# Kernel tuning notes

Hardware: AMD Instinct MI355X
Metric: run time of the kernel (lower is better)

The kernel has to match this reference:

```python
import jax, jax.numpy as jnp
from jax import lax
import numpy as np

D_MODEL = 1024
BATCH = 16
SEQ = 2048
DEPTH = 2
DEC_BATCH = 32
DEC_SEQ = 64

CHUNK = 64
N_EVEN = (DEPTH + 1) // 2
N_ODD = DEPTH // 2
EPS = 1e-6
A_HEADS = 16
A_KV_HEADS = 4
A_HEAD_DIM = 64
A_GROUP = A_HEADS // A_KV_HEADS
A_WIDTH = A_HEADS * A_HEAD_DIM
WINDOW = 128
WIN_CHUNKS = -(-WINDOW // CHUNK)
WIN_ROWS = WIN_CHUNKS * CHUNK
B_HEADS = 4
B_DK = 128
B_DV = 256
B_WIDTH = B_HEADS * B_DV
B_LOWRANK = 16
B_GATE_NORM = 16.0
C_WIDTH = 1536
C_BLOCKS = 8
C_BLOCK = C_WIDTH // C_BLOCKS
CONV_W = 4
LRU_C = 8.0
MIX_EVEN = A_WIDTH + B_WIDTH
SPLIT_EVEN = (A_WIDTH, A_KV_HEADS * A_HEAD_DIM, A_KV_HEADS * A_HEAD_DIM,
              B_HEADS * B_DK, B_HEADS * B_DK, B_WIDTH, B_LOWRANK, MIX_EVEN)
IN_EVEN = sum(SPLIT_EVEN)
IN_ODD = 2 * C_WIDTH


def _rmsnorm(x, g):
    xf = x.astype(jnp.float32)
    y = xf * lax.rsqrt(jnp.mean(xf * xf, axis=-1, keepdims=True) + EPS) * g.astype(jnp.float32)
    return y.astype(x.dtype)


def _split(z, sizes):
    offs = [int(o) for o in np.cumsum(sizes)[:-1]]
    return jnp.split(z, offs, axis=-1)


def _alibi_slopes():
    return 2.0 ** (-8.0 * jnp.arange(1, A_HEADS + 1, dtype=jnp.float32) / A_HEADS)


def _band(t):
    b, tl = t.shape[:2]
    nc = tl // CHUNK
    tp = jnp.pad(t, ((0, 0), (WIN_ROWS, 0), (0, 0), (0, 0)))
    tp = tp.reshape(b, nc + WIN_CHUNKS, CHUNK, t.shape[2], t.shape[3])
    return jnp.concatenate([tp[:, w:w + nc] for w in range(WIN_CHUNKS + 1)], axis=2)


def _sink_alibi_attention(qb, kb, vb, key_ok, sinks):
    lq, lk = qb.shape[2], kb.shape[2]
    s = jnp.einsum('bnikgd,bnjkd->bnkgij', qb, kb).astype(jnp.float32) * (A_HEAD_DIM ** -0.5)
    dist = jnp.abs(WIN_ROWS + jnp.arange(lq)[:, None] - jnp.arange(lk)[None, :]).astype(jnp.float32)
    slopes = _alibi_slopes().reshape(A_KV_HEADS, A_GROUP)
    s = s - slopes[:, :, None, None] * dist
    s = jnp.where(key_ok[None, :, None, None, None, :], s, jnp.float32(-1e30))
    sk = jnp.broadcast_to(sinks.astype(jnp.float32).reshape(A_KV_HEADS, A_GROUP)[:, :, None, None],
                          s.shape[:-1] + (1,))
    p = jax.nn.softmax(jnp.concatenate([s, sk], axis=-1), axis=-1)[..., :-1]
    o = jnp.einsum('bnkgij,bnjkd->bnikgd', p.astype(vb.dtype), vb)
    return o


def _gla(q, k, v, g, s0, blk):
    b, tl, h, dk = q.shape
    dv = v.shape[-1]
    n = tl // blk
    q = q.astype(jnp.float32).reshape(b, n, blk, h, dk)
    k = k.astype(jnp.float32).reshape(b, n, blk, h, dk)
    v = v.astype(jnp.float32).reshape(b, n, blk, h, dv)
    G = jnp.cumsum(g.reshape(b, n, blk, h, dk), axis=2)
    g_last = G[:, :, -1]
    qg = q * jnp.exp(G)
    kg = k * jnp.exp(-G)
    a = jnp.einsum('bnihd,bnjhd->bnhij', qg, kg)
    a = jnp.where(jnp.tril(jnp.ones((blk, blk), bool)), a, 0.0)
    o = jnp.einsum('bnhij,bnjhe->bnihe', a, v)
    kd = k * jnp.exp(g_last[:, :, None] - G)
    ds = jnp.einsum('bnjhd,bnjhe->bnhde', kd, v)

    def step(S, inp):
        dec, d = inp
        return jnp.exp(dec)[..., None] * S + d, S

    s_fin, s_in = lax.scan(step, s0, (jnp.moveaxis(g_last, 1, 0), jnp.moveaxis(ds, 1, 0)))
    o = o + jnp.einsum('bnihd,bnhde->bnihe', qg, jnp.moveaxis(s_in, 0, 1))
    return o.reshape(b, tl, h, dv), s_fin


def _even_layer(x, past, norm_g, w_in, w_lr, b_lr, sinks, gla_g, w_out):
    b, tl, _ = x.shape
    h = _rmsnorm(x, norm_g)
    z = h @ w_in
    aq, ak, av, bq, bk, bv, blr, gate = _split(z, SPLIT_EVEN)
    aq = aq.reshape(b, tl, A_KV_HEADS, A_GROUP, A_HEAD_DIM)
    ak = ak.reshape(b, tl, A_KV_HEADS, A_HEAD_DIM)
    av = av.reshape(b, tl, A_KV_HEADS, A_HEAD_DIM)
    if past is None:
        nc = tl // CHUNK
        qb = aq.reshape(b, nc, CHUNK, A_KV_HEADS, A_GROUP, A_HEAD_DIM)
        kb, vb = _band(ak), _band(av)
        key_pos = (jnp.arange(nc)[:, None] - WIN_CHUNKS) * CHUNK + jnp.arange(WIN_ROWS + CHUNK)[None, :]
        key_ok = key_pos >= 0
        new_k, new_v = ak[:, -WIN_ROWS:], av[:, -WIN_ROWS:]
        s0 = jnp.zeros((b, B_HEADS, B_DK, B_DV), jnp.float32)
        blk = CHUNK
    else:
        ck, cv, s0 = past
        qb = aq[:, None]
        kb = jnp.concatenate([ck.astype(ak.dtype), ak], axis=1)[:, None]
        vb = jnp.concatenate([cv.astype(av.dtype), av], axis=1)[:, None]
        key_ok = jnp.ones((1, WIN_ROWS + tl), bool)
        new_k, new_v = ak, av
        blk = tl
    ao = _sink_alibi_attention(qb, kb, vb, key_ok, sinks).reshape(b, tl, A_WIDTH)
    glog = jax.nn.log_sigmoid((blr @ w_lr + b_lr).astype(jnp.float32)) / B_GATE_NORM
    bo, s_new = _gla(bq.reshape(b, tl, B_HEADS, B_DK) * (B_DK ** -0.5),
                     bk.reshape(b, tl, B_HEADS, B_DK),
                     bv.reshape(b, tl, B_HEADS, B_DV),
                     glog.reshape(b, tl, B_HEADS, B_DK),
                     s0.astype(jnp.float32), blk)
    bo = _rmsnorm(bo, gla_g).reshape(b, tl, B_WIDTH).astype(x.dtype)
    y = jnp.concatenate([ao.astype(x.dtype), bo], axis=-1) * jax.nn.silu(gate)
    return x + y @ w_out, new_k, new_v, s_new


def _blockdiag(u, w, bias):
    b, tl = u.shape[:2]
    y = jnp.einsum('btnc,ncd->btnd', u.reshape(b, tl, C_BLOCKS, C_BLOCK), w)
    return y.reshape(b, tl, C_WIDTH) + bias


def _lin_comb(l, r):
    a1, b1 = l
    a2, b2 = r
    return a1 * a2, a2 * b1 + b2


def _odd_layer(x, hist, h0, norm_g, w_in, conv_w, conv_b, w_ra, b_ra, w_ri, b_ri, lam, w_out):
    b, tl, _ = x.shape
    h = _rmsnorm(x, norm_g)
    xb, gate = _split(h @ w_in, (C_WIDTH, C_WIDTH))
    xp = jnp.concatenate([hist.astype(xb.dtype), xb], axis=1)
    u = sum(xp[:, j:j + tl] * conv_w[j] for j in range(CONV_W)) + conv_b
    new_conv = xp[:, -(CONV_W - 1):]
    rg = jax.nn.sigmoid(_blockdiag(u, w_ra, b_ra).astype(jnp.float32))
    ig = jax.nn.sigmoid(_blockdiag(u, w_ri, b_ri).astype(jnp.float32))
    log_a = -LRU_C * rg * jax.nn.softplus(-lam.astype(jnp.float32))
    a = jnp.exp(log_a)
    bterm = jnp.sqrt(-jnp.expm1(2.0 * log_a)) * ig * u.astype(jnp.float32)
    bterm = bterm.at[:, 0].add(a[:, 0] * h0.astype(jnp.float32))
    _, hs = lax.associative_scan(_lin_comb, (a, bterm), axis=1)
    y = hs.astype(x.dtype) * jax.nn.silu(gate)
    return x + y @ w_out, new_conv, hs[:, -1]


def setup_inputs(seed: int = 0) -> dict:
    key = jax.random.key(seed)
    ks = jax.random.split(key, 32)
    f32 = jnp.float32
    nrm = lambda k, s, sc: jax.random.normal(k, s, f32) * sc
    u = jax.random.uniform(ks[26], (N_ODD, C_WIDTH), f32, 0.9, 0.999) ** (1.0 / LRU_C)
    return {
        "x_prompt": nrm(ks[0], (BATCH, SEQ, D_MODEL), 1.0),
        "x_sample": nrm(ks[1], (DEC_BATCH, DEC_SEQ, D_MODEL), 1.0),
        "cache_swa_k": nrm(ks[2], (N_EVEN, DEC_BATCH, WIN_ROWS, A_KV_HEADS, A_HEAD_DIM), 1.0),
        "cache_swa_v": nrm(ks[3], (N_EVEN, DEC_BATCH, WIN_ROWS, A_KV_HEADS, A_HEAD_DIM), 1.0),
        "state_gla": nrm(ks[4], (N_EVEN, DEC_BATCH, B_HEADS, B_DK, B_DV), 1.0),
        "cache_conv": nrm(ks[5], (N_ODD, DEC_BATCH, CONV_W - 1, C_WIDTH), 1.0),
        "state_lru": nrm(ks[6], (N_ODD, DEC_BATCH, C_WIDTH), 1.0),
        "norm_even": 1.0 + nrm(ks[7], (N_EVEN, D_MODEL), 0.02),
        "w_in_even": nrm(ks[8], (N_EVEN, D_MODEL, IN_EVEN), D_MODEL ** -0.5),
        "w_gate_lr": nrm(ks[9], (N_EVEN, B_LOWRANK, B_HEADS * B_DK), B_LOWRANK ** -0.5),
        "b_gate_lr": nrm(ks[10], (N_EVEN, B_HEADS * B_DK), 0.1),
        "sinks": nrm(ks[11], (N_EVEN, A_HEADS), 0.5),
        "gla_norm": 1.0 + nrm(ks[12], (N_EVEN, B_DV), 0.02),
        "w_out_even": nrm(ks[13], (N_EVEN, MIX_EVEN, D_MODEL), MIX_EVEN ** -0.5),
        "norm_odd": 1.0 + nrm(ks[14], (N_ODD, D_MODEL), 0.02),
        "w_in_odd": nrm(ks[15], (N_ODD, D_MODEL, IN_ODD), D_MODEL ** -0.5),
        "conv_w": nrm(ks[16], (N_ODD, CONV_W, C_WIDTH), CONV_W ** -0.5),
        "conv_b": nrm(ks[17], (N_ODD, C_WIDTH), 0.02),
        "w_rg_a": nrm(ks[18], (N_ODD, C_BLOCKS, C_BLOCK, C_BLOCK), C_BLOCK ** -0.5),
        "b_rg_a": nrm(ks[19], (N_ODD, C_WIDTH), 0.02),
        "w_rg_i": nrm(ks[20], (N_ODD, C_BLOCKS, C_BLOCK, C_BLOCK), C_BLOCK ** -0.5),
        "b_rg_i": nrm(ks[21], (N_ODD, C_WIDTH), 0.02),
        "lru_lambda": jnp.log(u / (1.0 - u)),
        "w_out_odd": nrm(ks[22], (N_ODD, C_WIDTH, D_MODEL), C_WIDTH ** -0.5),
        "norm_final": 1.0 + nrm(ks[23], (D_MODEL,), 0.02),
    }


def reference(x_prompt, x_sample, cache_swa_k, cache_swa_v, state_gla, cache_conv, state_lru,
              norm_even, w_in_even, w_gate_lr, b_gate_lr, sinks, gla_norm, w_out_even,
              norm_odd, w_in_odd, conv_w, conv_b, w_rg_a, b_rg_a, w_rg_i, b_rg_i, lru_lambda,
              w_out_odd, norm_final):
    xp, xs = x_prompt, x_sample
    pk, pv, pg, pc, pl = [], [], [], [], []
    sk, sv, sg, sc, sl = [], [], [], [], []
    for layer in range(DEPTH):
        if layer % 2 == 0:
            e = layer // 2
            wts = (norm_even[e], w_in_even[e], w_gate_lr[e], b_gate_lr[e], sinks[e], gla_norm[e], w_out_even[e])
            xp, k_, v_, s_ = _even_layer(xp, None, *wts)
            pk.append(k_); pv.append(v_); pg.append(s_)
            xs, k_, v_, s_ = _even_layer(xs, (cache_swa_k[e], cache_swa_v[e], state_gla[e]), *wts)
            sk.append(k_); sv.append(v_); sg.append(s_)
        else:
            o = layer // 2
            wts = (norm_odd[o], w_in_odd[o], conv_w[o], conv_b[o], w_rg_a[o], b_rg_a[o],
                   w_rg_i[o], b_rg_i[o], lru_lambda[o], w_out_odd[o])
            hist0 = jnp.zeros((xp.shape[0], CONV_W - 1, C_WIDTH), xp.dtype)
            h00 = jnp.zeros((xp.shape[0], C_WIDTH), jnp.float32)
            xp, c_, l_ = _odd_layer(xp, hist0, h00, *wts)
            pc.append(c_); pl.append(l_)
            xs, c_, l_ = _odd_layer(xs, cache_conv[o], state_lru[o], *wts)
            sc.append(c_); sl.append(l_)
    y_prompt = _rmsnorm(xp, norm_final)
    y_sample = _rmsnorm(xs, norm_final)
    new_swa_k_prompt = jnp.stack(pk)
    new_swa_v_prompt = jnp.stack(pv)
    new_gla_prompt = jnp.stack(pg)
    new_conv_prompt = jnp.stack(pc)
    new_lru_prompt = jnp.stack(pl)
    new_swa_k_sample = jnp.stack(sk)
    new_swa_v_sample = jnp.stack(sv)
    new_gla_sample = jnp.stack(sg)
    new_conv_sample = jnp.stack(sc)
    new_lru_sample = jnp.stack(sl)
    return (y_prompt, y_sample, new_swa_k_prompt, new_swa_v_prompt, new_gla_prompt, new_conv_prompt,
            new_lru_prompt, new_swa_k_sample, new_swa_v_sample, new_gla_sample, new_conv_sample,
            new_lru_sample)
```

## Files before the change

### kernel.hip

```cpp
#include <hip/hip_runtime.h>
#include <hip/hip_cooperative_groups.h>
#include <cstdio>
namespace cg = cooperative_groups;

#ifndef ONE_LAUNCH
#define ONE_LAUNCH 1
#endif

#define LAS __attribute__((address_space(3)))
typedef unsigned short bf16_t;
typedef short bf16x8 __attribute__((ext_vector_type(8)));
typedef short bf16x4 __attribute__((ext_vector_type(4)));
typedef float f32x4 __attribute__((ext_vector_type(4)));
typedef unsigned u32x4 __attribute__((ext_vector_type(4)));
typedef unsigned u32x2 __attribute__((ext_vector_type(2)));

constexpr int T_P = 32768, T_S = 2048, T = T_P + T_S, DM = 1024;
constexpr int NE_PAD = 6144;
constexpr int LDS_BYTES = 159744;
constexpr int NTHR = 512;
constexpr float EPS = 1e-6f;

constexpr size_t WS_WINE = 0;
constexpr size_t WS_WOUTE = WS_WINE + (size_t)NE_PAD * 1024 * 2;
constexpr size_t WS_WINO = WS_WOUTE + (size_t)1024 * 2048 * 2;
constexpr size_t WS_WOUTO = WS_WINO + (size_t)3072 * 1024 * 2;
constexpr size_t WS_WA = WS_WOUTO + (size_t)1024 * 1536 * 2;
constexpr size_t WS_WI = WS_WA + (size_t)8 * 192 * 192 * 2;
constexpr size_t WS_XB = WS_WI + (size_t)8 * 192 * 192 * 2;
constexpr size_t WS_RSTD0 = WS_XB + (size_t)T * 1024 * 2;
constexpr size_t WS_RSQ1 = WS_RSTD0 + (size_t)T * 4;
constexpr size_t WS_RSQ2 = WS_RSQ1 + (size_t)T * 4;
constexpr size_t WS_BOSQ = WS_RSQ2 + (size_t)T * 4;
constexpr size_t WS_Q = WS_BOSQ + (size_t)T * 16;
constexpr size_t WS_K = WS_Q + (size_t)T * 1024 * 2;
constexpr size_t WS_V = WS_K + (size_t)T * 256 * 2;
constexpr size_t WS_BQ = WS_V + (size_t)T * 256 * 2;
constexpr size_t WS_BK = WS_BQ + (size_t)T * 512 * 2;
constexpr size_t WS_BV = WS_BK + (size_t)T * 512 * 2;
constexpr size_t WS_GATE = WS_BV + (size_t)T * 1024 * 2;
constexpr size_t WS_BLR = WS_GATE + (size_t)T * 2048 * 2;
constexpr size_t WS_END = WS_BLR + (size_t)T * 512 * 2;
constexpr size_t WS_BAR = WS_END;
constexpr size_t WS_TOTAL = WS_BAR + 16384;
constexpr size_t WS_Z2 = WS_Q;
constexpr size_t WS_Y2 = WS_GATE;
static_assert(WS_Z2 + (size_t)T * 3072 * 2 <= WS_GATE, "Z2 alias");

constexpr size_t O_Y = 0;
constexpr size_t O_KP = (size_t)T * 1024;
constexpr size_t O_VP = O_KP + 524288;
constexpr size_t O_GP = O_VP + 524288;
constexpr size_t O_CP = O_GP + 2097152;
constexpr size_t O_LP = O_CP + 73728;
constexpr size_t O_KS = O_LP + 24576;
constexpr size_t O_VS = O_KS + 524288;
constexpr size_t O_GS = O_VS + 524288;
constexpr size_t O_CS = O_GS + 4194304;
constexpr size_t O_LS = O_CS + 147456;
constexpr size_t O_END = O_LS + 49152;

struct Params {
    const float* in[25];
    float* out;
    unsigned char* ws;
    int ph_lo, ph_hi;
};

__device__ __forceinline__ unsigned cvt_pk_bf16(float lo, float hi) { unsigned r; asm volatile("v_cvt_pk_bf16_f32 %0, %1, %2" : "=v"(r) : "v"(lo), "v"(hi)); return r; }
__device__ __forceinline__ bf16_t f2bf(float f) { return (bf16_t)(cvt_pk_bf16(f, 0.f) & 0xffffu); }
__device__ __forceinline__ float bf2f(bf16_t b) { return __uint_as_float(((unsigned)b) << 16); }
__device__ __forceinline__ float bflo(unsigned w) { return __uint_as_float(w << 16); }
__device__ __forceinline__ float bfhi(unsigned w) { return __uint_as_float(w & 0xffff0000u); }
__device__ __forceinline__ float rcpf_(float x) { return __builtin_amdgcn_rcpf(x); }
__device__ __forceinline__ float siluf(float x) { return x * rcpf_(1.f + __expf(-x)); }
__device__ __forceinline__ float sigmf(float x) { return rcpf_(1.f + __expf(-x)); }
__device__ __forceinline__ void lds_barrier() { asm volatile("s_waitcnt lgkmcnt(0)" ::: "memory"); __builtin_amdgcn_s_barrier(); asm volatile("" ::: "memory"); }
__device__ __forceinline__ bf16x8 pack8(const f32x4& a, const f32x4& b) {
    u32x4 p; p.x = cvt_pk_bf16(a[0], a[1]); p.y = cvt_pk_bf16(a[2], a[3]); p.z = cvt_pk_bf16(b[0], b[1]); p.w = cvt_pk_bf16(b[2], b[3]);
    return __builtin_bit_cast(bf16x8, p);
}
__device__ __forceinline__ bf16x8 cat4(const bf16x4 a, const bf16x4 b) { bf16x8 r; r[0] = a[0]; r[1] = a[1]; r[2] = a[2]; r[3] = a[3]; r[4] = b[0]; r[5] = b[1]; r[6] = b[2]; r[7] = b[3]; return r; }
__device__ __forceinline__ void unpack8(const u32x4 w, float (&v)[8]) { v[0] = bflo(w.x); v[1] = bfhi(w.x); v[2] = bflo(w.y); v[3] = bfhi(w.y); v[4] = bflo(w.z); v[5] = bfhi(w.z); v[6] = bflo(w.w); v[7] = bfhi(w.w); }
#define MFMA16(a, b, c) __builtin_amdgcn_mfma_f32_16x16x32_bf16((a), (b), (c), 0, 0, 0)

namespace pg8 {
constexpr int BM = 256, BK = 64, HALF = 128, HTB = HALF * BK * 2, STAGE_BYTES = 8 * HTB, NXCD = 8, WGM = 8;
__device__ __forceinline__ int lds_byte(int r, int c) { const int st = (r >> 4) * 2 + (c >> 5), rr = r & 15, cc = c & 31, ob = rr * 64 + cc * 2; return st * 1024 + (ob ^ (((ob >> 9) & 1) << 5)); }
__device__ __forceinline__ int perm32(int rho) { const int n = rho >> 4, i = rho & 15; return 8 * (i >> 2) + 4 * n + (i & 3); }
__device__ __forceinline__ void stage_rc(int b, int& R, int& C) { const int st = b / 1024, sb = b % 1024, swz = sb ^ (((sb >> 9) & 1) << 5); R = (st >> 1) * 16 + swz / 64; C = (st & 1) * 32 + (swz % 64) / 2; }
struct Unit { int pm, pn; };
struct Gemm { const bf16_t* A; const bf16_t* Bt; int M, N, K; };
struct StaticOrder {
    int nM, nN, nwg, G, c;
    __device__ void init(int M, int N, int G_, int c_) { nM = M / BM; nN = N / BM; nwg = nM * nN; G = G_; c = c_; }
    __device__ __forceinline__ bool next(int i, Unit& u) const {
        const long Lx = (long)i * G + c; if (Lx >= nwg) return false;
        int wgid = (int)Lx; { const int q = nwg / NXCD, r = nwg % NXCD, xcd = wgid % NXCD, off = wgid / NXCD; wgid = (xcd < r ? xcd * (q + 1) : r * (q + 1) + (xcd - r) * q) + off; }
        const int nig = WGM * nN, gid = wgid / nig, fm = gid * WGM, gsz = (nM - fm) < WGM ? (nM - fm) : WGM;
        u.pm = fm + ((wgid % nig) % gsz); u.pn = (wgid % nig) / gsz; return true;
    }
};

template <class Epi>
__device__ __forceinline__ void gemm_phase(LAS unsigned char* lds, const Gemm g, const StaticOrder& S, const Epi& E) {
    const int tid = threadIdx.x, wid = __builtin_amdgcn_readfirstlane(tid >> 6), lane = tid & 63, wr = wid >> 2, wc = wid & 3, fr = lane & 15, fq = lane >> 4;
    const int K = g.K, nt = K / BK;
    unsigned voffA[2], voffB[2];
#pragma unroll
    for (int i = 0; i < 2; ++i) { int R, C; stage_rc(tid * 16 + i * 8192, R, C); const int Rb = Epi::PERM ? ((R & ~31) + perm32(R & 31)) : R;
        voffA[i] = (unsigned)(R * K + C) * 2u; voffB[i] = (unsigned)(Rb * K + C) * 2u; }
    const size_t kstep = (size_t)(BK * 2);
    const size_t hstep = (size_t)HALF * K * 2;
    const size_t tstep = 2 * hstep;
    const unsigned ldsw = (unsigned)wid * 1024u;
    const int aoff = lds_byte(wr * 64 + fr, fq * 8), boff = lds_byte(wc * 32 + fr, fq * 8);
#define PG8_SA(b, h) (((b) * 2 + (h)) * HTB)
#define PG8_SB(b, h) ((4 + (b) * 2 + (h)) * HTB)
#define PG8_STAGE(bufoff, gbase, voff) do { _Pragma("unroll") for (int _i = 0; _i < 2; ++_i) \
        __builtin_amdgcn_global_load_lds((const unsigned*)((const char*)(gbase) + (voff)[_i]), (LAS unsigned*)(lds + (bufoff) + ldsw + _i * 8192), 16, 0, 0); } while (0)
#define PG8_LDA(dst, b, h) do { _Pragma("unroll") for (int m = 0; m < 4; ++m) _Pragma("unroll") for (int k = 0; k < 2; ++k) dst[m][k] = *(const LAS bf16x8*)(lds + PG8_SA(b, h) + aoff + m * 2048 + k * 1024); } while (0)
#define PG8_LDB(dst, b, h) do { _Pragma("unroll") for (int n = 0; n < 2; ++n) _Pragma("unroll") for (int k = 0; k < 2; ++k) dst[n][k] = *(const LAS bf16x8*)(lds + PG8_SB(b, h) + boff + n * 2048 + k * 1024); } while (0)
#define PG8_MMA(ai, bj, At, Bt) do { __builtin_amdgcn_s_setprio(1); _Pragma("unroll") for (int m = 0; m < 4; ++m) _Pragma("unroll") for (int n = 0; n < 2; ++n) _Pragma("unroll") for (int k = 0; k < 2; ++k) \
        acc[ai][bj][m][n] = __builtin_amdgcn_mfma_f32_16x16x32_bf16(Bt[n][k], At[m][k], acc[ai][bj][m][n], 0, 0, 0); __builtin_amdgcn_s_setprio(0); } while (0)
#define PG8_WAIT_V(n) asm volatile("s_waitcnt vmcnt(" #n ")" ::: "memory")
#define PG8_WAIT_L(n) asm volatile("s_waitcnt lgkmcnt(" #n ")" ::: "memory")
#define PG8_BAR __builtin_amdgcn_s_barrier()
#define PG8_SCHED __builtin_amdgcn_sched_barrier(0)
    Unit cur, nxt; int ui = 0;
    if (!S.next(0, cur)) return;
    f32x4 acc[2][2][4][2];
#pragma unroll
    for (int a = 0; a < 2; ++a)
#pragma unroll
        for (int b = 0; b < 2; ++b)
#pragma unroll
            for (int m = 0; m < 4; ++m)
#pragma unroll
                for (int n = 0; n < 2; ++n) acc[a][b][m][n] = (f32x4){0.f, 0.f, 0.f, 0.f};
    bf16x8 At[4][2], B0[2][2], B1[2][2];
    const char* cA = (const char*)g.A + (size_t)cur.pm * tstep; const char* cB = (const char*)g.Bt + (size_t)cur.pn * tstep;
    PG8_STAGE(PG8_SB(0, 0), cB, voffB); PG8_STAGE(PG8_SB(0, 1), cB + hstep, voffB); PG8_STAGE(PG8_SA(0, 0), cA, voffA); PG8_STAGE(PG8_SA(0, 1), cA + hstep, voffA);
    if (wr == 1) PG8_BAR;
    PG8_WAIT_V(2); PG8_BAR;
    PG8_STAGE(PG8_SB(1, 0), cB + kstep, voffB); PG8_STAGE(PG8_SA(1, 0), cA + kstep, voffA); PG8_STAGE(PG8_SB(1, 1), cB + hstep + kstep, voffB);
    PG8_WAIT_V(6); PG8_BAR;
    for (;;) {
        const bool has_next = S.next(ui + 1, nxt);
        const char* nA = has_next ? (const char*)g.A + (size_t)nxt.pm * tstep : cA; const char* nB = has_next ? (const char*)g.Bt + (size_t)nxt.pn * tstep : cB;
        for (int t = 0; t < nt; t += 2) {
            const bool last = (t == nt - 2);
            const char* a1 = cA + (size_t)(t + 1) * kstep;
            const char* a2 = last ? nA : cA + (size_t)(t + 2) * kstep; const char* b2 = last ? nB : cB + (size_t)(t + 2) * kstep;
            const char* a3 = a2 + kstep; const char* b3 = b2 + kstep;
            PG8_LDB(B0, 0, 0); PG8_LDB(B1, 0, 1); PG8_SCHED; PG8_LDA(At, 0, 0); PG8_STAGE(PG8_SA(1, 1), a1 + hstep, voffA);
            PG8_WAIT_V(8); PG8_WAIT_L(0); PG8_BAR; PG8_MMA(0, 0, At, B0); PG8_MMA(0, 1, At, B1); PG8_BAR; PG8_SCHED;
            PG8_LDA(At, 0, 1); PG8_STAGE(PG8_SB(0, 0), b2, voffB); PG8_STAGE(PG8_SB(0, 1), b2 + hstep, voffB); PG8_STAGE(PG8_SA(0, 0), a2, voffA);
            PG8_WAIT_V(8); PG8_WAIT_L(0); PG8_BAR; PG8_MMA(1, 0, At, B0); PG8_MMA(1, 1, At, B1); PG8_BAR; PG8_SCHED;
            PG8_LDB(B0, 1, 0); PG8_LDB(B1, 1, 1); PG8_SCHED; PG8_LDA(At, 1, 0); PG8_STAGE(PG8_SA(0, 1), a2 + hstep, voffA);
            PG8_WAIT_V(8); PG8_WAIT_L(0); PG8_BAR; PG8_MMA(0, 0, At, B0); PG8_MMA(0, 1, At, B1); PG8_BAR; PG8_SCHED;
            PG8_LDA(At, 1, 1); PG8_STAGE(PG8_SB(1, 0), b3, voffB); PG8_STAGE(PG8_SB(1, 1), b3 + hstep, voffB); PG8_STAGE(PG8_SA(1, 0), a3, voffA);
            PG8_WAIT_V(8); PG8_WAIT_L(0); PG8_BAR; PG8_MMA(1, 0, At, B0); PG8_MMA(1, 1, At, B1); PG8_BAR; PG8_SCHED;
        }
        if (wr == 0) PG8_BAR;
        E(acc, cur, wr, wc, fr, fq);
        if (!has_next) break;
#pragma unroll
        for (int a = 0; a < 2; ++a)
#pragma unroll
            for (int b = 0; b < 2; ++b)
#pragma unroll
                for (int m = 0; m < 4; ++m)
#pragma unroll
                    for (int n = 0; n < 2; ++n) acc[a][b][m][n] = (f32x4){0.f, 0.f, 0.f, 0.f};
        cur = nxt; cA = nA; cB = nB; ++ui;
        if (wr == 1) PG8_BAR;
    }
    PG8_WAIT_V(0);
    PG8_BAR;
#undef PG8_SA
#undef PG8_SB
#undef PG8_STAGE
#undef PG8_LDA
#undef PG8_LDB
#undef PG8_MMA
#undef PG8_WAIT_V
#undef PG8_WAIT_L
#undef PG8_BAR
#undef PG8_SCHED
}
}

typedef f32x4 AccT[2][2][4][2];

struct EpiInEven {
    static constexpr bool PERM = true;
    unsigned char* ws; float* out; const float* rstd; const float* blr_b;
    __device__ __forceinline__ void operator()(const AccT& acc, const pg8::Unit& u, int wr, int wc, int fr, int fq) const {
        const int pn = u.pn;
        bf16_t* base; int ld, coff; float sc = 1.f;
        if (pn < 4) { base = (bf16_t*)(ws + WS_Q); ld = 1024; coff = pn * 256; sc = 0.125f * 1.4426950408889634f; }
        else if (pn == 4) { base = (bf16_t*)(ws + WS_K); ld = 256; coff = 0; }
        else if (pn == 5) { base = (bf16_t*)(ws + WS_V); ld = 256; coff = 0; }
        else if (pn < 8) { base = (bf16_t*)(ws + WS_BQ); ld = 512; coff = (pn - 6) * 256; sc = 0.08838834764831845f; }
        else if (pn < 10) { base = (bf16_t*)(ws + WS_BK); ld = 512; coff = (pn - 8) * 256; }
        else if (pn < 14) { base = (bf16_t*)(ws + WS_BV); ld = 1024; coff = (pn - 10) * 256; }
        else if (pn < 22) { base = (bf16_t*)(ws + WS_GATE); ld = 2048; coff = (pn - 14) * 256; }
        else { base = (bf16_t*)(ws + WS_BLR); ld = 512; coff = (pn - 22) * 256; }
        const int row0 = u.pm * 256 + wr * 64 + fr;
        const int ct = wc * 32 + 8 * fq;
        float rsv[8];
#pragma unroll
        for (int it = 0; it < 8; ++it) rsv[it] = rstd[row0 + (it >> 2) * 128 + (it & 3) * 16];
        if (pn >= 22) {
#pragma unroll
            for (int ai = 0; ai < 2; ++ai)
#pragma unroll
                for (int m = 0; m < 4; ++m) {
                    const int row = row0 + ai * 128 + m * 16; const float rs = rsv[ai * 4 + m];
#pragma unroll
                    for (int bj = 0; bj < 2; ++bj) {
                        const int cg = coff + ct + bj * 128;
                        const f32x4 b0 = *(const f32x4*)(blr_b + cg), b1 = *(const f32x4*)(blr_b + cg + 4);
                        f32x4 x0 = acc[ai][bj][m][0] * rs + b0, x1 = acc[ai][bj][m][1] * rs + b1;
#pragma unroll
                        for (int j = 0; j < 4; ++j) { x0[j] = (fminf(x0[j], 0.f) - __logf(1.f + __expf(-fabsf(x0[j])))) * (1.f / 16.f); x1[j] = (fminf(x1[j], 0.f) - __logf(1.f + __expf(-fabsf(x1[j])))) * (1.f / 16.f); }
                        u32x4 w; w.x = cvt_pk_bf16(x0[0], x0[1]); w.y = cvt_pk_bf16(x0[2], x0[3]); w.z = cvt_pk_bf16(x1[0], x1[1]); w.w = cvt_pk_bf16(x1[2], x1[3]);
                        *(u32x4*)(base + (size_t)row * 512 + cg) = w;
                    }
                }
            return;
        }
// ... 31 lines not shown
#define EOR_LOAD(S, IT) do { const int row_ = row0 + ((IT) >> 2) * 128 + ((IT) & 3) * 16; \
            const float* xr_ = (row_ < T_P) ? xin_p + (size_t)row_ * 1024 : xin_s + (size_t)(row_ - T_P) * 1024; \
            r[S][0] = *(const f32x4*)(xr_ + col0); r[S][1] = *(const f32x4*)(xr_ + col0 + 16); r[S][2] = *(const f32x4*)(xr_ + col0 + 128); r[S][3] = *(const f32x4*)(xr_ + col0 + 144); } while (0)
        EOR_LOAD(0, 0); EOR_LOAD(1, 1);
#pragma unroll
        for (int it = 0; it < 8; ++it) {
            if (it + 2 < 8) { if ((it + 2) % 3 == 0) EOR_LOAD(0, it + 2); else if ((it + 2) % 3 == 1) EOR_LOAD(1, it + 2); else EOR_LOAD(2, it + 2); }
            const int ai = it >> 2, m = it & 3;
            const int row = row0 + ai * 128 + m * 16;
            float ss = 0.f;
#pragma unroll
            for (int bj = 0; bj < 2; ++bj)
#pragma unroll
                for (int n = 0; n < 2; ++n) {
                    const int col = col0 + bj * 128 + n * 16;
                    const f32x4 v = acc[ai][bj][m][n] + r[it % 3][bj * 2 + n];
                    if (!WRITE_BF) *(f32x4*)(xo + (size_t)row * 1024 + col) = v;
                    if (WRITE_BF) { u32x2 w; w.x = cvt_pk_bf16(v[0], v[1]); w.y = cvt_pk_bf16(v[2], v[3]); *(u32x2*)(xb + (size_t)row * 1024 + col) = w; }
                    ss += v[0] * v[0] + v[1] * v[1] + v[2] * v[2] + v[3] * v[3];
                }
            ss += __shfl_xor(ss, 16); ss += __shfl_xor(ss, 32);
            if (fq == 0) atomicAdd(rowsq + row, ss);
        }
#undef EOR_LOAD
    }
};

struct EpiOutResB {
    static constexpr bool PERM = false;
    bf16_t* xb; float* rowsq;
    __device__ __forceinline__ void operator()(const AccT& acc, const pg8::Unit& u, int wr, int wc, int fr, int fq) const {
        const int row0 = u.pm * 256 + wr * 64 + fr, col0 = u.pn * 256 + wc * 32 + 4 * fq;
        u32x2 r[3][4];
#define EOB_LOAD(S, IT) do { const bf16_t* xr_ = xb + (size_t)(row0 + ((IT) >> 2) * 128 + ((IT) & 3) * 16) * 1024 + col0; \
            r[S][0] = *(const u32x2*)(xr_); r[S][1] = *(const u32x2*)(xr_ + 16); r[S][2] = *(const u32x2*)(xr_ + 128); r[S][3] = *(const u32x2*)(xr_ + 144); } while (0)
        EOB_LOAD(0, 0); EOB_LOAD(1, 1);
#pragma unroll
        for (int it = 0; it < 8; ++it) {
            if (it + 2 < 8) { if ((it + 2) % 3 == 0) EOB_LOAD(0, it + 2); else if ((it + 2) % 3 == 1) EOB_LOAD(1, it + 2); else EOB_LOAD(2, it + 2); }
            const int ai = it >> 2, m = it & 3;
            const int row = row0 + ai * 128 + m * 16;
            float ss = 0.f;
#pragma unroll
            for (int bj = 0; bj < 2; ++bj)
#pragma unroll
                for (int n = 0; n < 2; ++n) {
                    const int col = col0 + bj * 128 + n * 16;
                    const u32x2 rw = r[it % 3][bj * 2 + n];
                    f32x4 v = acc[ai][bj][m][n];
                    v[0] += bflo(rw.x); v[1] += bfhi(rw.x); v[2] += bflo(rw.y); v[3] += bfhi(rw.y);
                    u32x2 w; w.x = cvt_pk_bf16(v[0], v[1]); w.y = cvt_pk_bf16(v[2], v[3]);
                    *(u32x2*)(xb + (size_t)row * 1024 + col) = w;
                    ss += v[0] * v[0] + v[1] * v[1] + v[2] * v[2] + v[3] * v[3];
                }
            ss += __shfl_xor(ss, 16); ss += __shfl_xor(ss, 32);
            if (fq == 0) atomicAdd(rowsq + row, ss);
        }
#undef EOB_LOAD
    }
};

struct EpiInOdd {
    static constexpr bool PERM = true;
    bf16_t* z2; const float* rowsq;
    __device__ __forceinline__ void operator()(const AccT& acc, const pg8::Unit& u, int wr, int wc, int fr, int fq) const {
        const int row0 = u.pm * 256 + wr * 64 + fr, col0 = u.pn * 256 + wc * 32 + 8 * fq;
        float rsv[8];
#pragma unroll
        for (int it = 0; it < 8; ++it) rsv[it] = rowsq[row0 + (it >> 2) * 128 + (it & 3) * 16];
#pragma unroll
        for (int ai = 0; ai < 2; ++ai)
#pragma unroll
            for (int m = 0; m < 4; ++m) {
                const int row = row0 + ai * 128 + m * 16; const float rs = rsqrtf(rsv[ai * 4 + m] * (1.f / 1024.f) + EPS);
#pragma unroll
                for (int bj = 0; bj < 2; ++bj) {
                    const f32x4 v0 = acc[ai][bj][m][0] * rs, v1 = acc[ai][bj][m][1] * rs;
                    u32x4 w; w.x = cvt_pk_bf16(v0[0], v0[1]); w.y = cvt_pk_bf16(v0[2], v0[3]); w.z = cvt_pk_bf16(v1[0], v1[1]); w.w = cvt_pk_bf16(v1[2], v1[3]);
                    *(u32x4*)(z2 + (size_t)row * 3072 + col0 + bj * 128) = w;
                }
            }
    }
};

template <int MODE>
__device__ __forceinline__ void transpose_w(const float* __restrict__ src, int K, int Nsrc, bf16_t* __restrict__ dst, int Ndst, const float* __restrict__ gain, long gtid, long gsz) {
    const long total = (long)(K / 8) * Ndst;
#pragma unroll 4
    for (long it = gtid; it < total; it += gsz) {
        const int n = (int)(it % Ndst), k8 = (int)(it / Ndst);
        int sc = n;
        if (MODE == 1) { if (n < 3584) sc = n; else sc = n + 16; }
        u32x4 w = {0u, 0u, 0u, 0u};
        if (sc >= 0) {
            const float* s = src + (size_t)(k8 * 8) * Nsrc + sc;
            float v0 = s[0], v1 = s[(size_t)Nsrc], v2 = s[(size_t)2 * Nsrc], v3 = s[(size_t)3 * Nsrc], v4 = s[(size_t)4 * Nsrc], v5 = s[(size_t)5 * Nsrc], v6 = s[(size_t)6 * Nsrc], v7 = s[(size_t)7 * Nsrc];
            if (gain) { const f32x4 g0 = *(const f32x4*)(gain + k8 * 8), g1 = *(const f32x4*)(gain + k8 * 8 + 4); v0 *= g0[0]; v1 *= g0[1]; v2 *= g0[2]; v3 *= g0[3]; v4 *= g1[0]; v5 *= g1[1]; v6 *= g1[2]; v7 *= g1[3]; }
            w.x = cvt_pk_bf16(v0, v1); w.y = cvt_pk_bf16(v2, v3); w.z = cvt_pk_bf16(v4, v5); w.w = cvt_pk_bf16(v6, v7);
        }
        *(u32x4*)(dst + (size_t)n * K + k8 * 8) = w;
    }
}

__device__ __forceinline__ void phase0(const Params& p) {
    unsigned char* ws = p.ws;
    const long gtid = (long)blockIdx.x * NTHR + threadIdx.x, gsz = (long)gridDim.x * NTHR;
    transpose_w<1>(p.in[8], 1024, 5648, (bf16_t*)(ws + WS_WINE), 5632, p.in[7], gtid, gsz);
    for (long it = gtid; it < 128L * 512; it += gsz) {
        const int n = (int)(it & 511), k8 = (int)(it >> 9);
        float wl[16];
#pragma unroll
        for (int r = 0; r < 16; ++r) wl[r] = p.in[9][r * 512 + n];
        float v[8];
#pragma unroll
        for (int i = 0; i < 8; ++i) {
            const float* wr_ = p.in[8] + (size_t)(k8 * 8 + i) * 5648 + 3584;
            float a = 0.f;
#pragma unroll
            for (int r4 = 0; r4 < 4; ++r4) { const f32x4 x = *(const f32x4*)(wr_ + r4 * 4); a += x[0] * wl[r4 * 4] + x[1] * wl[r4 * 4 + 1] + x[2] * wl[r4 * 4 + 2] + x[3] * wl[r4 * 4 + 3]; }
            v[i] = a * p.in[7][k8 * 8 + i];
        }
        u32x4 w; w.x = cvt_pk_bf16(v[0], v[1]); w.y = cvt_pk_bf16(v[2], v[3]); w.z = cvt_pk_bf16(v[4], v[5]); w.w = cvt_pk_bf16(v[6], v[7]);
        *(u32x4*)((bf16_t*)(ws + WS_WINE) + (size_t)(5632 + n) * 1024 + k8 * 8) = w;
    }
    transpose_w<0>(p.in[13], 2048, 1024, (bf16_t*)(ws + WS_WOUTE), 1024, nullptr, gtid, gsz);
    transpose_w<0>(p.in[15], 1024, 3072, (bf16_t*)(ws + WS_WINO), 3072, p.in[14], gtid, gsz);
    transpose_w<0>(p.in[23], 1536, 1024, (bf16_t*)(ws + WS_WOUTO), 1024, nullptr, gtid, gsz);
    for (int nb = 0; nb < 8; ++nb) {
        transpose_w<0>(p.in[18] + nb * 192 * 192, 192, 192, (bf16_t*)(ws + WS_WA) + nb * 192 * 192, 192, nullptr, gtid, gsz);
        transpose_w<0>(p.in[20] + nb * 192 * 192, 192, 192, (bf16_t*)(ws + WS_WI) + nb * 192 * 192, 192, nullptr, gtid, gsz);
    }
    { float* z = (float*)(ws + WS_RSQ1); const long nz = (long)T * 2; for (long i = gtid; i < nz; i += gsz) z[i] = 0.f; }
    const int lane = threadIdx.x & 63; const int gw = (int)(gtid >> 6), nw = (int)(gsz >> 6);
    bf16_t* xb = (bf16_t*)(ws + WS_XB); float* rstd = (float*)(ws + WS_RSTD0);
#pragma unroll 4
    for (int row = gw; row < T; row += nw) {
        const float* xr = (row < T_P) ? p.in[0] + (size_t)row * 1024 : p.in[1] + (size_t)(row - T_P) * 1024;
        float ss = 0.f;
#pragma unroll
        for (int i = 0; i < 4; ++i) {
            const f32x4 v = *(const f32x4*)(xr + i * 256 + lane * 4);
            ss += v[0] * v[0] + v[1] * v[1] + v[2] * v[2] + v[3] * v[3];
            u32x2 w; w.x = cvt_pk_bf16(v[0], v[1]); w.y = cvt_pk_bf16(v[2], v[3]);
            *(u32x2*)(xb + (size_t)row * 1024 + i * 256 + lane * 4) = w;
        }
#pragma unroll
        for (int o = 32; o >= 1; o >>= 1) ss += __shfl_xor(ss, o);
        if (lane == 0) rstd[row] = rsqrtf(ss * (1.f / 1024.f) + EPS);
    }
}

__device__ __forceinline__ void attn_item(const Params& p, LAS unsigned char* L, int item, bf16_t* Yd, int ldd) {
    unsigned char* ws = p.ws;
    const int tid = threadIdx.x, lane = tid & 63, w = tid >> 6, r16 = lane & 15, q4 = lane >> 4;
    LAS bf16_t* Ks = (LAS bf16_t*)L;
    LAS bf16_t* Vs = (LAS bf16_t*)(L + 192 * 72 * 2);
    const unsigned vbase = (unsigned)(size_t)L + 192u * 72u * 2u;
    const bf16_t* Qb = (const bf16_t*)(ws + WS_Q); const bf16_t* Kb = (const bf16_t*)(ws + WS_K); const bf16_t* Vb = (const bf16_t*)(ws + WS_V);
    const bf16_t* Yb = (const bf16_t*)(ws + WS_GATE);
    const bool smp = item >= 2048;
    int b, c, kh; size_t row0;
    if (!smp) { kh = item & 3; c = (item >> 2) & 31; b = item >> 7; row0 = (size_t)b * 2048 + c * 64; }
    else { const int i2 = item - 2048; kh = i2 & 3; b = i2 >> 2; c = 0; row0 = (size_t)T_P + b * 64; }
    const int g = w >> 1, i0 = (w & 1) * 32, h = kh * 4 + g;
    bf16x8 qf[2][2];
#pragma unroll
// ... 543 lines not shown
    }
}

#define XB_TMO      128
#define XB_XCNT(j)  (256  + 64 * (j))
#define XB_XSUB(j)  (1280 + 64 * (j))
#define XB_XGEN(j)  (2304 + 64 * (j))
#define XB_TOP      3328
#define XB_TOPGEN   3392
#define XCD_BAR_WORDS 3456
#define XB_SPIN_CAP (1u << 18)
__device__ __forceinline__ unsigned xb_ld(unsigned* p)              { return __hip_atomic_load(p, __ATOMIC_RELAXED, __HIP_MEMORY_SCOPE_AGENT); }
__device__ __forceinline__ unsigned xb_add(unsigned* p, unsigned v) { return __hip_atomic_fetch_add(p, v, __ATOMIC_RELAXED, __HIP_MEMORY_SCOPE_AGENT); }
__device__ __forceinline__ unsigned xb_xcc_id() { return (unsigned)__builtin_amdgcn_s_getreg((3 << 11) | 20) & 0xFu; }
#define XB_SPIN(cond, bar) do { unsigned _sp = 0; while (cond) { __builtin_amdgcn_s_sleep(1); \
    if ((++_sp & 255u) == 0u) { if (xb_ld(&(bar)[XB_TMO])) break; if (_sp > XB_SPIN_CAP) { atomicAdd(&(bar)[XB_TMO], 1u); break; } } } } while (0)
struct XcdBarrier { unsigned* bar; unsigned x; volatile LAS unsigned* st; };
__device__ __forceinline__ XcdBarrier xcd_barrier_post(unsigned* bar, volatile LAS unsigned* st) {
    XcdBarrier b; b.bar = bar; b.x = xb_xcc_id(); b.st = st;
    if (threadIdx.x == 0) (void)xb_add(&bar[XB_XCNT(b.x)], 1u);
    return b;
}
__device__ __forceinline__ void xcd_barrier_complete(unsigned* bar, unsigned x, unsigned& nloc, unsigned& nx) {
    const unsigned G = gridDim.x * gridDim.y * gridDim.z;
    unsigned sum, cnt, mine, sp = 0u;
    for (;;) {
        sum = 0u; cnt = 0u; mine = 0u;
#pragma unroll
        for (unsigned j = 0; j < 16; ++j) { const unsigned c = xb_ld(&bar[XB_XCNT(j)]); sum += c; cnt += (c > 0u) ? 1u : 0u; mine = (j == x) ? c : mine; }
        if (sum == G) break;
        __builtin_amdgcn_s_sleep(1);
        if ((++sp & 255u) == 0u) { if (xb_ld(&bar[XB_TMO])) break; if (sp > XB_SPIN_CAP) { atomicAdd(&bar[XB_TMO], 1u); break; } }
    }
    nloc = mine > 0u ? mine : 1u; nx = cnt > 0u ? cnt : 1u;
}
__device__ __forceinline__ void xcd_barrier(const XcdBarrier& b) {
    asm volatile("s_waitcnt vmcnt(0)" ::: "memory");
    __syncthreads();
    if (threadIdx.x == 0) {
        unsigned* bar = b.bar;
        __builtin_amdgcn_s_waitcnt(0);
        unsigned nloc = b.st[0], nx = b.st[1];
        if (nloc == 0u) { xcd_barrier_complete(bar, b.x, nloc, nx); b.st[0] = nloc; b.st[1] = nx; }
        const unsigned old = xb_add(&bar[XB_XSUB(b.x)], 1u);
        const unsigned gen = old / nloc;
        if (old + 1u == (gen + 1u) * nloc) {
            __builtin_amdgcn_fence(__ATOMIC_RELEASE, "agent");
            asm volatile("s_waitcnt vmcnt(0)" ::: "memory");
            const unsigned og = xb_add(&bar[XB_TOP], 1u);
            const unsigned tg = og / nx;
            if (og + 1u == (tg + 1u) * nx) xb_add(&bar[XB_TOPGEN], 1u);
            else XB_SPIN(xb_ld(&bar[XB_TOPGEN]) == tg, bar);
            __builtin_amdgcn_fence(__ATOMIC_ACQUIRE, "agent");
            xb_add(&bar[XB_XGEN(b.x)], 1u);
            asm volatile("s_waitcnt vmcnt(0)" ::: "memory");
        } else {
            XB_SPIN(xb_ld(&bar[XB_XGEN(b.x)]) == gen, bar);
            __builtin_amdgcn_fence(__ATOMIC_ACQUIRE, "agent");
            asm volatile("s_waitcnt vmcnt(0)" ::: "memory");
        }
    }
    __syncthreads();
}

__global__ void __launch_bounds__(NTHR) mega(Params p) {
    extern __shared__ __attribute__((aligned(16))) unsigned char lds_raw[];
    LAS unsigned char* L = (LAS unsigned char*)lds_raw;
    cg::grid_group grid = cg::this_grid();
    unsigned char* ws = p.ws;
    const int lo = p.ph_lo, hi = p.ph_hi;
    LAS unsigned* stw = (LAS unsigned*)(L + (LDS_BYTES - 16));
    if (threadIdx.x < 4) stw[threadIdx.x] = 0u;
    __syncthreads();
    const XcdBarrier xb = xcd_barrier_post((unsigned*)(ws + WS_BAR), (volatile LAS unsigned*)stw);
#ifndef PHMASK
#define PHMASK 0x1ff
#endif
#define IN(k) (((PHMASK >> (k)) & 1) && lo <= (k) && (k) < hi)
#define SEAM(k) do { if (IN(k) && IN((k) + 1)) xcd_barrier(xb); } while (0)
    if (hi > 1000) grid.sync();
    if (IN(0)) phase0(p);
    SEAM(0);
    if (IN(1)) {
        pg8::Gemm g{(const bf16_t*)(ws + WS_XB), (const bf16_t*)(ws + WS_WINE), T, NE_PAD, 1024};
        pg8::StaticOrder S; S.init(T, NE_PAD, gridDim.x, blockIdx.x);
        EpiInEven E{ws, p.out, (const float*)(ws + WS_RSTD0), p.in[10]};
        pg8::gemm_phase<EpiInEven>(L, g, S, E);
    }
    SEAM(1);
    if (IN(2)) { phase2a(p, L); xcd_barrier(xb); phase2b(p, L); }
    SEAM(2);
    if (IN(3)) phase3(p);
    SEAM(3);
    if (IN(4)) {
        pg8::Gemm g{(const bf16_t*)(ws + WS_GATE), (const bf16_t*)(ws + WS_WOUTE), T, 1024, 2048};
        pg8::StaticOrder S; S.init(T, 1024, gridDim.x, blockIdx.x);
        EpiOutResB E{(bf16_t*)(ws + WS_XB), (float*)(ws + WS_RSQ1)};
        pg8::gemm_phase<EpiOutResB>(L, g, S, E);
    }
    SEAM(4);
    if (IN(5)) {
        pg8::Gemm g{(const bf16_t*)(ws + WS_XB), (const bf16_t*)(ws + WS_WINO), T, 3072, 1024};
        pg8::StaticOrder S; S.init(T, 3072, gridDim.x, blockIdx.x);
        EpiInOdd E{(bf16_t*)(ws + WS_Z2), (const float*)(ws + WS_RSQ1)};
        pg8::gemm_phase<EpiInOdd>(L, g, S, E);
    }
    SEAM(5);
    if (IN(6)) phase6(p, L);
    SEAM(6);
    if (IN(7)) {
        pg8::Gemm g{(const bf16_t*)(ws + WS_Y2), (const bf16_t*)(ws + WS_WOUTO), T, 1024, 1536};
        pg8::StaticOrder S; S.init(T, 1024, gridDim.x, blockIdx.x);
        EpiOutResB E{(bf16_t*)(ws + WS_XB), (float*)(ws + WS_RSQ2)};
        pg8::gemm_phase<EpiOutResB>(L, g, S, E);
    }
    SEAM(7);
    if (IN(8)) phase8(p);
#undef IN
#undef SEAM
}

extern "C" void kernel_launch(void* const* d_in, const int* in_sizes, int n_in, void* d_out, int out_size, void* d_ws, size_t ws_size, hipStream_t stream) {
    static int grid_blocks = 0;
    if (grid_blocks == 0) {
        if (n_in != 25 || (size_t)out_size != O_END || ws_size < WS_TOTAL) { fprintf(stderr, "kernel_launch: unexpected shapes n_in %d out %d ws %zu (need %zu)\n", n_in, out_size, ws_size, (size_t)WS_END); grid_blocks = -1; return; }
        int dev = 0, cus = 0, per_cu = 0;
        (void)hipGetDevice(&dev);
        (void)hipDeviceGetAttribute(&cus, hipDeviceAttributeMultiprocessorCount, dev);
        if (hipFuncSetAttribute((const void*)mega, hipFuncAttributeMaxDynamicSharedMemorySize, LDS_BYTES) != hipSuccess) { fprintf(stderr, "kernel_launch: hipFuncSetAttribute failed\n"); }
        if (hipOccupancyMaxActiveBlocksPerMultiprocessor(&per_cu, (const void*)mega, NTHR, LDS_BYTES) != hipSuccess || per_cu < 1) per_cu = 1;
        (void)hipGetLastError();
        grid_blocks = cus * per_cu;
        if (grid_blocks <= 0) grid_blocks = 256;
    }
    if (grid_blocks < 0) return;
    Params p{};
    for (int i = 0; i < 25; ++i) p.in[i] = (const float*)d_in[i];
    p.out = (float*)d_out; p.ws = (unsigned char*)d_ws;
#if ONE_LAUNCH
#ifdef PROBE_X
    { const int seq[3][2] = {{0, PROBE_Y + 1}, {PROBE_X, PROBE_Y + 1}, {PROBE_Y + 1, 9}};
      for (int li = 0; li < 3; ++li) { if (seq[li][0] >= seq[li][1]) continue; p.ph_lo = seq[li][0]; p.ph_hi = seq[li][1]; void* args[] = {&p};
        (void)hipMemsetAsync((char*)d_ws + WS_BAR, 0, 16384, stream);
        hipError_t e = hipLaunchCooperativeKernel((const void*)mega, dim3(grid_blocks), dim3(NTHR), args, LDS_BYTES, stream);
        if (e != hipSuccess) fprintf(stderr, "cooperative launch failed: %s (grid %d)\n", hipGetErrorString(e), grid_blocks); } }
#else
    p.ph_lo = 0; p.ph_hi = 9;
    (void)hipMemsetAsync((char*)d_ws + WS_BAR, 0, 16384, stream);
    { void* args[] = {&p}; hipError_t e = hipLaunchCooperativeKernel((const void*)mega, dim3(grid_blocks), dim3(NTHR), args, LDS_BYTES, stream);
      if (e != hipSuccess) fprintf(stderr, "cooperative launch failed: %s (grid %d)\n", hipGetErrorString(e), grid_blocks); }
#endif
#else
    for (int ph = 0; ph < 9; ++ph) {
        p.ph_lo = ph; p.ph_hi = ph + 1;
        (void)hipMemsetAsync((char*)d_ws + WS_BAR, 0, 16384, stream);
        void* args[] = {&p}; hipError_t e = hipLaunchCooperativeKernel((const void*)mega, dim3(grid_blocks), dim3(NTHR), args, LDS_BYTES, stream);
        if (e != hipSuccess) fprintf(stderr, "cooperative launch %d failed: %s (grid %d)\n", ph, hipGetErrorString(e), grid_blocks);
    }
#endif
}
```

Before: 1.561 ms.

## Split-K the tail tiles of the output-projection GEMMs to fill the grid

For the two output-projection GEMMs (M=34816, N=1024), there are 136×4=544 tiles of 256x256, so with 256 workgroups the last wave leaves most of the grid idle. When the grid is exactly 256 blocks, the first 512 tiles run as before and the remaining 32 tiles are split along K into 8 or 6 slices. Each slice writes fp32 partials to workspace, then after a barrier a grid-wide reduction adds them into the residual stream and accumulates row sums of squares atomically. This trades extra partial-sum traffic, one more barrier and atomics for better load balance at the tail wave.

Result: no change. 1.550 ms (-0.7%).

```diff
diff --git a/kernel.hip b/kernel.hip
--- a/kernel.hip
+++ b/kernel.hip
@@ -89,29 +89,40 @@
 __device__ __forceinline__ int lds_byte(int r, int c) { const int st = (r >> 4) * 2 + (c >> 5), rr = r & 15, cc = c & 31, ob = rr * 64 + cc * 2; return st * 1024 + (ob ^ (((ob >> 9) & 1) << 5)); }
 __device__ __forceinline__ int perm32(int rho) { const int n = rho >> 4, i = rho & 15; return 8 * (i >> 2) + 4 * n + (i & 3); }
 __device__ __forceinline__ void stage_rc(int b, int& R, int& C) { const int st = b / 1024, sb = b % 1024, swz = sb ^ (((sb >> 9) & 1) << 5); R = (st >> 1) * 16 + swz / 64; C = (st & 1) * 32 + (swz % 64) / 2; }
-struct Unit { int pm, pn; };
-struct Gemm { const bf16_t* A; const bf16_t* Bt; int M, N, K; };
+struct Unit { int pm, pn; unsigned koff; int aux; };
+struct Gemm { const bf16_t* A; const bf16_t* Bt; int M, N, K, ld; };
 struct StaticOrder {
-    int nM, nN, nwg, G, c;
-    __device__ void init(int M, int N, int G_, int c_) { nM = M / BM; nN = N / BM; nwg = nM * nN; G = G_; c = c_; }
+    int nM, nN, nwg, G, c, nrun;
+    __device__ void init(int M, int N, int G_, int c_, int nrun_ = -1) { nM = M / BM; nN = N / BM; nwg = nM * nN; G = G_; c = c_; nrun = (nrun_ < 0 || nrun_ > nwg) ? nwg : nrun_; }
+    __device__ __forceinline__ void map(int Lx, Unit& u) const {
+        int wgid = Lx; { const int q = nwg / NXCD, r = nwg % NXCD, xcd = wgid % NXCD, off = wgid / NXCD; wgid = (xcd < r ? xcd * (q + 1) : r * (q + 1) + (xcd - r) * q) + off; }
+        const int nig = WGM * nN, gid = wgid / nig, fm = gid * WGM, gsz = (nM - fm) < WGM ? (nM - fm) : WGM;
+        u.pm = fm + ((wgid % nig) % gsz); u.pn = (wgid % nig) / gsz; u.koff = 0u; u.aux = 0;
+    }
     __device__ __forceinline__ bool next(int i, Unit& u) const {
-        const long Lx = (long)i * G + c; if (Lx >= nwg) return false;
-        int wgid = (int)Lx; { const int q = nwg / NXCD, r = nwg % NXCD, xcd = wgid % NXCD, off = wgid / NXCD; wgid = (xcd < r ? xcd * (q + 1) : r * (q + 1) + (xcd - r) * q) + off; }
-        const int nig = WGM * nN, gid = wgid / nig, fm = gid * WGM, gsz = (nM - fm) < WGM ? (nM - fm) : WGM;
-        u.pm = fm + ((wgid % nig) % gsz); u.pn = (wgid % nig) / gsz; return true;
+        const long Lx = (long)i * G + c; if (Lx >= nrun) return false;
+        map((int)Lx, u); return true;
     }
 };
-
-template <class Epi>
-__device__ __forceinline__ void gemm_phase(LAS unsigned char* lds, const Gemm g, const StaticOrder& S, const Epi& E) {
+struct SliceOrder {
+    StaticOrder base; int first, nsl; unsigned kbytes;
+    __device__ __forceinline__ bool next(int i, Unit& u) const {
+        if (i != 0 || base.c >= 32 * nsl) return false;
+        const int ui = base.c / nsl, sl = base.c % nsl;
+        base.map(first + ui, u); u.koff = (unsigned)sl * kbytes; u.aux = sl * 32 + ui; return true;
+    }
+};
+
+template <class Epi, class Sched>
+__device__ __forceinline__ void gemm_phase(LAS unsigned char* lds, const Gemm g, const Sched& S, const Epi& E) {
     const int tid = threadIdx.x, wid = __builtin_amdgcn_readfirstlane(tid >> 6), lane = tid & 63, wr = wid >> 2, wc = wid & 3, fr = lane & 15, fq = lane >> 4;
-    const int K = g.K, nt = K / BK;
+    const int K = g.K, ld = g.ld, nt = K / BK;
     unsigned voffA[2], voffB[2];
 #pragma unroll
     for (int i = 0; i < 2; ++i) { int R, C; stage_rc(tid * 16 + i * 8192, R, C); const int Rb = Epi::PERM ? ((R & ~31) + perm32(R & 31)) : R;
-        voffA[i] = (unsigned)(R * K + C) * 2u; voffB[i] = (unsigned)(Rb * K + C) * 2u; }
+        voffA[i] = (unsigned)(R * ld + C) * 2u; voffB[i] = (unsigned)(Rb * ld + C) * 2u; }
     const size_t kstep = (size_t)(BK * 2);
-    const size_t hstep = (size_t)HALF * K * 2;
+    const size_t hstep = (size_t)HALF * ld * 2;
     const size_t tstep = 2 * hstep;
     const unsigned ldsw = (unsigned)wid * 1024u;
     const int aoff = lds_byte(wr * 64 + fr, fq * 8), boff = lds_byte(wc * 32 + fr, fq * 8);
@@ -139,7 +150,7 @@
 #pragma unroll
                 for (int n = 0; n < 2; ++n) acc[a][b][m][n] = (f32x4){0.f, 0.f, 0.f, 0.f};
     bf16x8 At[4][2], B0[2][2], B1[2][2];
-    const char* cA = (const char*)g.A + (size_t)cur.pm * tstep; const char* cB = (const char*)g.Bt + (size_t)cur.pn * tstep;
+    const char* cA = (const char*)g.A + (size_t)cur.pm * tstep + cur.koff; const char* cB = (const char*)g.Bt + (size_t)cur.pn * tstep + cur.koff;
     PG8_STAGE(PG8_SB(0, 0), cB, voffB); PG8_STAGE(PG8_SB(0, 1), cB + hstep, voffB); PG8_STAGE(PG8_SA(0, 0), cA, voffA); PG8_STAGE(PG8_SA(0, 1), cA + hstep, voffA);
     if (wr == 1) PG8_BAR;
     PG8_WAIT_V(2); PG8_BAR;
@@ -147,7 +158,7 @@
     PG8_WAIT_V(6); PG8_BAR;
     for (;;) {
         const bool has_next = S.next(ui + 1, nxt);
-        const char* nA = has_next ? (const char*)g.A + (size_t)nxt.pm * tstep : cA; const char* nB = has_next ? (const char*)g.Bt + (size_t)nxt.pn * tstep : cB;
+        const char* nA = has_next ? (const char*)g.A + (size_t)nxt.pm * tstep + nxt.koff : cA; const char* nB = has_next ? (const char*)g.Bt + (size_t)nxt.pn * tstep + nxt.koff : cB;
         for (int t = 0; t < nt; t += 2) {
             const bool last = (t == nt - 2);
             const char* a1 = cA + (size_t)(t + 1) * kstep;
@@ -345,6 +356,40 @@
             }
     }
 };
+
+struct EpiPartial {
+    static constexpr bool PERM = false;
+    float* P;
+    __device__ __forceinline__ void operator()(const AccT& acc, const pg8::Unit& u, int wr, int wc, int fr, int fq) const {
+        float* base = P + (size_t)u.aux * 65536 + (size_t)(wr * 64 + fr) * 256 + wc * 32 + 4 * fq;
+#pragma unroll
+        for (int ai = 0; ai < 2; ++ai)
+#pragma unroll
+            for (int m = 0; m < 4; ++m)
+#pragma unroll
+                for (int bj = 0; bj < 2; ++bj)
+#pragma unroll
+                    for (int n = 0; n < 2; ++n) *(f32x4*)(base + (size_t)(ai * 128 + m * 16) * 256 + bj * 128 + n * 16) = acc[ai][bj][m][n];
+    }
+};
+__device__ __forceinline__ void splitk_reduce(const pg8::StaticOrder& S, int first, int nsl, const float* P, bf16_t* xb, float* rowsq) {
+    const int lane = threadIdx.x & 63;
+    const int gw = (int)((blockIdx.x * NTHR + threadIdx.x) >> 6), nw = (int)((gridDim.x * NTHR) >> 6);
+    for (int ri = gw; ri < 32 * 256; ri += nw) {
+        const int ui = ri >> 8, r = ri & 255;
+        pg8::Unit u; S.map(first + ui, u);
+        const int row = u.pm * 256 + r, col = u.pn * 256 + lane * 4;
+        const u32x2 rw = *(const u32x2*)(xb + (size_t)row * 1024 + col);
+        f32x4 v = {bflo(rw.x), bfhi(rw.x), bflo(rw.y), bfhi(rw.y)};
+        for (int sl = 0; sl < nsl; ++sl) v += *(const f32x4*)(P + ((size_t)(sl * 32 + ui) * 256 + r) * 256 + lane * 4);
+        u32x2 w; w.x = cvt_pk_bf16(v[0], v[1]); w.y = cvt_pk_bf16(v[2], v[3]);
+        *(u32x2*)(xb + (size_t)row * 1024 + col) = w;
+        float ss = v[0] * v[0] + v[1] * v[1] + v[2] * v[2] + v[3] * v[3];
+#pragma unroll
+        for (int o = 32; o >= 1; o >>= 1) ss += __shfl_xor(ss, o);
+        if (lane == 0) atomicAdd(rowsq + row, ss);
+    }
+}
 
 template <int MODE>
 __device__ __forceinline__ void transpose_w(const float* __restrict__ src, int K, int Nsrc, bf16_t* __restrict__ dst, int Ndst, const float* __restrict__ gain, long gtid, long gsz) {
@@ -1054,10 +1099,10 @@
     if (IN(0)) phase0(p);
     SEAM(0);
     if (IN(1)) {
-        pg8::Gemm g{(const bf16_t*)(ws + WS_XB), (const bf16_t*)(ws + WS_WINE), T, NE_PAD, 1024};
+        pg8::Gemm g{(const bf16_t*)(ws + WS_XB), (const bf16_t*)(ws + WS_WINE), T, NE_PAD, 1024, 1024};
         pg8::StaticOrder S; S.init(T, NE_PAD, gridDim.x, blockIdx.x);
         EpiInEven E{ws, p.out, (const float*)(ws + WS_RSTD0), p.in[10]};
-        pg8::gemm_phase<EpiInEven>(L, g, S, E);
+        pg8::gemm_phase<EpiInEven, pg8::StaticOrder>(L, g, S, E);
     }
     SEAM(1);
     if (IN(2)) { phase2a(p, L); xcd_barrier(xb); phase2b(p, L); }
@@ -1065,26 +1110,44 @@
     if (IN(3)) phase3(p);
     SEAM(3);
     if (IN(4)) {
-        pg8::Gemm g{(const bf16_t*)(ws + WS_GATE), (const bf16_t*)(ws + WS_WOUTE), T, 1024, 2048};
-        pg8::StaticOrder S; S.init(T, 1024, gridDim.x, blockIdx.x);
+        const bool split = (gridDim.x == 256);
+        pg8::Gemm g{(const bf16_t*)(ws + WS_GATE), (const bf16_t*)(ws + WS_WOUTE), T, 1024, 2048, 2048};
+        pg8::StaticOrder S; S.init(T, 1024, gridDim.x, blockIdx.x, split ? 512 : -1);
         EpiOutResB E{(bf16_t*)(ws + WS_XB), (float*)(ws + WS_RSQ1)};
-        pg8::gemm_phase<EpiOutResB>(L, g, S, E);
+        pg8::gemm_phase<EpiOutResB, pg8::StaticOrder>(L, g, S, E);
+        if (split) {
+            pg8::Gemm gs{(const bf16_t*)(ws + WS_GATE), (const bf16_t*)(ws + WS_WOUTE), T, 1024, 256, 2048};
+            pg8::SliceOrder SS{S, 512, 8, 512u};
+            EpiPartial EP{(float*)(ws + WS_Q)};
+            pg8::gemm_phase<EpiPartial, pg8::SliceOrder>(L, gs, SS, EP);
+            xcd_barrier(xb);
+            splitk_reduce(S, 512, 8, (const float*)(ws + WS_Q), (bf16_t*)(ws + WS_XB), (float*)(ws + WS_RSQ1));
+        }
     }
     SEAM(4);
     if (IN(5)) {
-        pg8::Gemm g{(const bf16_t*)(ws + WS_XB), (const bf16_t*)(ws + WS_WINO), T, 3072, 1024};
+        pg8::Gemm g{(const bf16_t*)(ws + WS_XB), (const bf16_t*)(ws + WS_WINO), T, 3072, 1024, 1024};
         pg8::StaticOrder S; S.init(T, 3072, gridDim.x, blockIdx.x);
         EpiInOdd E{(bf16_t*)(ws + WS_Z2), (const float*)(ws + WS_RSQ1)};
-        pg8::gemm_phase<EpiInOdd>(L, g, S, E);
+        pg8::gemm_phase<EpiInOdd, pg8::StaticOrder>(L, g, S, E);
     }
     SEAM(5);
     if (IN(6)) phase6(p, L);
     SEAM(6);
     if (IN(7)) {
-        pg8::Gemm g{(const bf16_t*)(ws + WS_Y2), (const bf16_t*)(ws + WS_WOUTO), T, 1024, 1536};
-        pg8::StaticOrder S; S.init(T, 1024, gridDim.x, blockIdx.x);
+        const bool split = (gridDim.x == 256);
+        pg8::Gemm g{(const bf16_t*)(ws + WS_Y2), (const bf16_t*)(ws + WS_WOUTO), T, 1024, 1536, 1536};
+        pg8::StaticOrder S; S.init(T, 1024, gridDim.x, blockIdx.x, split ? 512 : -1);
         EpiOutResB E{(bf16_t*)(ws + WS_XB), (float*)(ws + WS_RSQ2)};
-        pg8::gemm_phase<EpiOutResB>(L, g, S, E);
+        pg8::gemm_phase<EpiOutResB, pg8::StaticOrder>(L, g, S, E);
+        if (split) {
+            pg8::Gemm gs{(const bf16_t*)(ws + WS_Y2), (const bf16_t*)(ws + WS_WOUTO), T, 1024, 256, 1536};
+            pg8::SliceOrder SS{S, 512, 6, 512u};
+            EpiPartial EP{(float*)(ws + WS_Q)};
+            pg8::gemm_phase<EpiPartial, pg8::SliceOrder>(L, gs, SS, EP);
+            xcd_barrier(xb);
+            splitk_reduce(S, 512, 6, (const float*)(ws + WS_Q), (bf16_t*)(ws + WS_XB), (float*)(ws + WS_RSQ2));
+        }
     }
     SEAM(7);
     if (IN(8)) phase8(p);
```
